# Kernel tuning notes

Measured on AMD Instinct MI355X. Metric: run time of the kernel, lower is better.

The kernel has to match this reference:

```python
"""Two layers of a causal hybrid decoder trunk with parallel head groups (Hymba-style).

Each layer:
  x -> x + W_out · concat[ A(h), B(h), C(h) ],  h = RMSNorm(x)
  x -> x + SwiGLU(RMSNorm(x))
where ONE combined input projection W_in produces every column consumed by the three mixers:
  A: chunked causal spatial-gating MLP (gMLP SGU, 128-position chunks, per-group 128x128 lower-triangular W_s)
  B: gated DeltaNet (short causal conv on q/k/v, L2-normed q/k, per-head decay, delta rule, chunked WY form)
  C: LongNet-style dilated sliding-window attention, branches (128,1),(512,4),(2048,16), keys gathered by stride,
     QK-norm, ALiBi, branch outputs combined by their softmax denominators.
Input  x: (BATCH, SEQ, D_MODEL) float32.  Output: (BATCH, SEQ, D_MODEL).
"""
import jax, jax.numpy as jnp
from jax import lax
import numpy as np

D_MODEL = 2048
BATCH = 8
SEQ = 2048
DEPTH = 2

HEAD_DIM = 128
A_GROUPS = 4
A_WIDTH = A_GROUPS * HEAD_DIM
A_CHUNK = 128
B_HEADS = 6
B_WIDTH = B_HEADS * HEAD_DIM
B_CONV = 4
B_CHUNK = 64
C_HEADS = 6
C_WIDTH = C_HEADS * HEAD_DIM
C_BRANCHES = ((128, 1), (512, 4), (2048, 16))
C_BLOCK = 128
MIX_WIDTH = A_WIDTH + B_WIDTH + C_WIDTH
FFN_HIDDEN = -(-8 * D_MODEL // (3 * 256)) * 256
IN_SIZES = (A_WIDTH, A_WIDTH,
            B_WIDTH, B_WIDTH, B_WIDTH, B_WIDTH, B_HEADS, B_HEADS,
            C_WIDTH, C_WIDTH, C_WIDTH)
IN_TOTAL = sum(IN_SIZES)
EPS = 1e-6


def rms_norm(x, g):
    xf = x.astype(jnp.float32)
    y = xf * lax.rsqrt(jnp.mean(xf * xf, axis=-1, keepdims=True) + EPS)
    return (y * g.astype(jnp.float32)).astype(x.dtype)


def l2_norm(x):
    return x * lax.rsqrt(jnp.sum(x * x, axis=-1, keepdims=True) + EPS)


def chunked_spatial_gating(u, v, sgu_g, w_s, b_s):
    bsz, s, _ = u.shape
    nc = s // A_CHUNK
    u = jax.nn.gelu(u)
    v = rms_norm(jax.nn.gelu(v).reshape(bsz, s, A_GROUPS, HEAD_DIM), sgu_g)
    v = v.reshape(bsz, nc, A_CHUNK, A_GROUPS, HEAD_DIM)
    causal = jnp.tril(jnp.ones((A_CHUNK, A_CHUNK), dtype=bool))
    w = jnp.where(causal[None], w_s, jnp.zeros_like(w_s)).astype(v.dtype)
    z = jnp.einsum('gij,bcjgd->bcigd', w, v) + b_s.T.astype(v.dtype)[None, None, :, :, None]
    return u * z.reshape(bsz, s, A_WIDTH)


def causal_depthwise_conv(x, w):
    k = w.shape[0]
    s = x.shape[1]
    xp = jnp.pad(x, ((0, 0), (k - 1, 0), (0, 0)))
    return sum(xp[:, j:j + s] * w[j].astype(x.dtype) for j in range(k))


def gated_delta_net(q, k, v, gate, beta_logit, a, conv_w, a_log, dt_bias, o_norm_g):
    bsz, s, _ = q.shape
    f32 = jnp.float32
    qkv = jax.nn.silu(causal_depthwise_conv(jnp.concatenate([q, k, v], axis=-1), conv_w))
    q, k, v = jnp.split(qkv, 3, axis=-1)
    to_heads = lambda t: t.reshape(bsz, s, B_HEADS, HEAD_DIM).transpose(0, 2, 1, 3).astype(f32)
    q = l2_norm(to_heads(q)) * (HEAD_DIM ** -0.5)
    k = l2_norm(to_heads(k))
    v = to_heads(v)
    beta = jax.nn.sigmoid(beta_logit.astype(f32)).transpose(0, 2, 1)
    g = (-jnp.exp(a_log.astype(f32))[None, None, :]
         * jax.nn.softplus(a.astype(f32) + dt_bias.astype(f32)[None, None, :])).transpose(0, 2, 1)
    nc = s // B_CHUNK
    chunk = lambda t: t.reshape(t.shape[:2] + (nc, B_CHUNK) + t.shape[3:])
    q, k, v, beta, g = map(chunk, (q, k, v, beta, g))
    g = jnp.cumsum(g, axis=-1)
    causal = jnp.tril(jnp.ones((B_CHUNK, B_CHUNK), dtype=bool))
    strict = jnp.tril(jnp.ones((B_CHUNK, B_CHUNK), dtype=bool), -1)
    gdiff = g[..., :, None] - g[..., None, :]
    decay_mat = jnp.exp(jnp.where(causal, gdiff, -jnp.inf))
    k_beta = k * beta[..., None]
    a_mat = jnp.einsum('bhnid,bhnjd->bhnij', k_beta, k) * jnp.where(strict, decay_mat, 0.0)
    m = a_mat + jnp.eye(B_CHUNK, dtype=f32)
    rhs = jnp.concatenate([v * beta[..., None], k_beta * jnp.exp(g)[..., None]], axis=-1)
    sol = lax.linalg.triangular_solve(m, rhs, left_side=True, lower=True, unit_diagonal=True)
    u_vals, w_keys = jnp.split(sol, 2, axis=-1)
    attn_intra = jnp.einsum('bhnid,bhnjd->bhnij', q, k) * decay_mat

    def step(state, xs):
        q_c, k_c, u_c, w_c, g_c, attn_c = xs
        v_new = u_c - jnp.einsum('bhik,bhkv->bhiv', w_c, state)
        o_c = (jnp.einsum('bhik,bhkv->bhiv', q_c * jnp.exp(g_c)[..., None], state)
               + jnp.einsum('bhij,bhjv->bhiv', attn_c, v_new))
        g_last = g_c[..., -1:]
        state = (state * jnp.exp(g_last)[..., None]
                 + jnp.einsum('bhik,bhiv->bhkv', k_c * jnp.exp(g_last - g_c)[..., None], v_new))
        return state, o_c

    xs = tuple(jnp.moveaxis(t, 2, 0) for t in (q, k, u_vals, w_keys, g, attn_intra))
    state0 = jnp.zeros((bsz, B_HEADS, HEAD_DIM, HEAD_DIM), f32)
    _, o = lax.scan(step, state0, xs)
    o = jnp.moveaxis(o, 0, 2).reshape(bsz, B_HEADS, s, HEAD_DIM).transpose(0, 2, 1, 3)
    gate = gate.reshape(bsz, s, B_HEADS, HEAD_DIM)
    y = rms_norm(o, o_norm_g) * jax.nn.silu(gate.astype(f32))
    return y.astype(gate.dtype).reshape(bsz, s, B_WIDTH)


def dilated_branch(q, k, v, slopes, window, dilation):
    bsz, s, h, hd = q.shape
    span = window // dilation
    seg = s // dilation
    nb = -(-seg // C_BLOCK)
    lp = nb * C_BLOCK

    def to_blocks(t):
        t = t.reshape(bsz, seg, dilation, h, hd)
        t = jnp.pad(t, ((0, 0), (0, lp - seg), (0, 0), (0, 0), (0, 0)))
        return t.reshape(bsz, nb, C_BLOCK, dilation, h, hd)

    qb, kb, vb = map(to_blocks, (q, k, v))
    prev = lambda t: jnp.pad(t, ((0, 0), (1, 0), (0, 0), (0, 0), (0, 0), (0, 0)))[:, :-1]
    kb = jnp.concatenate([prev(kb), kb], axis=2)
    vb = jnp.concatenate([prev(vb), vb], axis=2)
    scores = jnp.einsum('bnqrhd,bnkrhd->bnrhqk', qb, kb).astype(jnp.float32) * (hd ** -0.5)
    qi = jnp.arange(C_BLOCK)[:, None]
    kj = jnp.arange(2 * C_BLOCK)[None, :]
    delta = C_BLOCK + qi - kj
    in_band = (delta >= 0) & (delta <= span)
    key_exists = (jnp.arange(nb)[:, None, None] > 0) | (kj >= C_BLOCK)[None]
    mask = in_band[None] & key_exists
    bias = -slopes[:, None, None] * (delta * dilation).astype(jnp.float32)[None]
    sc = jnp.where(mask[None, :, None, None], scores + bias[None, None, None], -jnp.inf)
    mx = jnp.max(sc, axis=-1, keepdims=True)
    p = jnp.exp(sc - mx)
    den = jnp.sum(p, axis=-1, keepdims=True)
    out = jnp.einsum('bnrhqk,bnkrhd->bnqrhd', (p / den).astype(v.dtype), vb)
    lse = (mx + jnp.log(den))[..., 0]
    out = out.reshape(bsz, lp, dilation, h, hd)[:, :seg].reshape(bsz, s, h, hd)
    lse = lse.transpose(0, 1, 4, 2, 3).reshape(bsz, lp, dilation, h)[:, :seg].reshape(bsz, s, h)
    return out, lse


def dilated_attention(q, k, v, q_g, k_g, slopes):
    bsz, s, _ = q.shape
    to_heads = lambda t: t.reshape(bsz, s, C_HEADS, HEAD_DIM)
    q = rms_norm(to_heads(q), q_g)
    k = rms_norm(to_heads(k), k_g)
    v = to_heads(v)
    outs, lses = zip(*(dilated_branch(q, k, v, slopes, w, r) for (w, r) in C_BRANCHES))
    wts = jax.nn.softmax(jnp.stack(lses, axis=0), axis=0)
    out = jnp.sum(wts[..., None] * jnp.stack(outs, axis=0).astype(jnp.float32), axis=0)
    return out.astype(v.dtype).reshape(bsz, s, C_WIDTH)


def setup_inputs(seed: int = 0) -> dict:
    key = jax.random.key(seed)
    ks = jax.random.split(key, 16)
    f32 = jnp.float32
    nrm = lambda k, shape, scale: jax.random.normal(k, shape, f32) * scale
    gain = lambda k, shape: 1.0 + 0.02 * jax.random.normal(k, shape, f32)
    dt = jnp.exp(jax.random.uniform(ks[7], (DEPTH, B_HEADS), f32, np.log(1e-3), np.log(1e-1)))
    return {
        "x": jax.random.normal(ks[0], (BATCH, SEQ, D_MODEL), f32),
        "norm1_g": gain(ks[1], (DEPTH, D_MODEL)),
        "w_in": nrm(ks[2], (DEPTH, D_MODEL, IN_TOTAL), D_MODEL ** -0.5),
        "sgu_norm_g": gain(ks[3], (DEPTH, A_GROUPS, HEAD_DIM)),
        "w_spatial": nrm(ks[4], (DEPTH, A_GROUPS, A_CHUNK, A_CHUNK), A_CHUNK ** -0.5),
        "b_spatial": gain(ks[5], (DEPTH, A_GROUPS, A_CHUNK)),
        "conv_w": nrm(ks[6], (DEPTH, B_CONV, 3 * B_WIDTH), B_CONV ** -0.5),
        "a_log": jnp.log(jax.random.uniform(ks[8], (DEPTH, B_HEADS), f32, 1.0, 16.0)),
        "dt_bias": dt + jnp.log(-jnp.expm1(-dt)),
        "o_norm_g": gain(ks[9], (DEPTH, HEAD_DIM)),
        "q_norm_g": gain(ks[10], (DEPTH, HEAD_DIM)),
        "k_norm_g": gain(ks[11], (DEPTH, HEAD_DIM)),
        "w_out": nrm(ks[12], (DEPTH, MIX_WIDTH, D_MODEL), MIX_WIDTH ** -0.5),
        "norm2_g": gain(ks[13], (DEPTH, D_MODEL)),
        "w_gate_up": nrm(ks[14], (DEPTH, D_MODEL, 2 * FFN_HIDDEN), D_MODEL ** -0.5),
        "w_down": nrm(ks[15], (DEPTH, FFN_HIDDEN, D_MODEL), FFN_HIDDEN ** -0.5),
    }


def reference(x, norm1_g, w_in, sgu_norm_g, w_spatial, b_spatial, conv_w, a_log, dt_bias,
              o_norm_g, q_norm_g, k_norm_g, w_out, norm2_g, w_gate_up, w_down):
    slopes = jnp.exp2(-8.0 * (jnp.arange(C_HEADS, dtype=jnp.float32) + 1.0) / C_HEADS)
    offsets = np.cumsum(IN_SIZES)[:-1].tolist()
    for layer in range(DEPTH):
        h = rms_norm(x, norm1_g[layer])
        proj = jnp.einsum('bsd,de->bse', h, w_in[layer])
        (a_u, a_v, b_q, b_k, b_v, b_gate, b_beta, b_a, c_q, c_k, c_v) = jnp.split(proj, offsets, axis=-1)
        y_a = chunked_spatial_gating(a_u, a_v, sgu_norm_g[layer], w_spatial[layer], b_spatial[layer])
        y_b = gated_delta_net(b_q, b_k, b_v, b_gate, b_beta, b_a, conv_w[layer], a_log[layer],
                              dt_bias[layer], o_norm_g[layer])
        y_c = dilated_attention(c_q, c_k, c_v, q_norm_g[layer], k_norm_g[layer], slopes)
        mix = jnp.concatenate([y_a, y_b, y_c], axis=-1)
        x = x + jnp.einsum('bse,ed->bsd', mix, w_out[layer])
        h = rms_norm(x, norm2_g[layer])
        gt, up = jnp.split(jnp.einsum('bsd,df->bsf', h, w_gate_up[layer]), 2, axis=-1)
        x = x + jnp.einsum('bsf,fd->bsd', jax.nn.silu(gt) * up, w_down[layer])
    return x
```

## Files before the change

kernel.hip:

```cpp
#include <hip/hip_runtime.h>
#include <hip/hip_cooperative_groups.h>
#include <cstdio>
#include <cstdint>
namespace cg = cooperative_groups;
namespace pg8 {
#define PG8_LAS __attribute__((address_space(3)))
typedef unsigned short bf16_t;
typedef short bf16x8 __attribute__((ext_vector_type(8)));
typedef float f32x4 __attribute__((ext_vector_type(4)));
typedef unsigned u32x4 __attribute__((ext_vector_type(4)));
constexpr int BM = 256, BK = 64, HALF = 128, HTB = HALF * BK * 2  , STAGE_BYTES = 8 * HTB, NXCD = 8, WGM = 8;

__host__ __device__ __forceinline__ int lds_byte(int r, int c) { const int st = (r >> 4) * 2 + (c >> 5), rr = r & 15, cc = c & 31, ob = rr * 64 + cc * 2; return st * 1024 + (ob ^ (((ob >> 9) & 1) << 5)); }
__host__ __device__ __forceinline__ void stage_rc(int b, int& R, int& C) { const int st = b / 1024, sb = b % 1024, swz = sb ^ (((sb >> 9) & 1) << 5); R = (st >> 1) * 16 + swz / 64; C = (st & 1) * 32 + (swz % 64) / 2; }
__host__ __device__ __forceinline__ int perm32(int rho) { const int n = rho >> 4, i = rho & 15; return 8 * (i >> 2) + 4 * n + (i & 3); }

struct Unit { int pm, pn; };
struct Gemm { const bf16_t* A; const bf16_t* Bt; int M, N, K; };

struct StaticOrder {
    int nM, nN, nwg, G, c;
    __host__ __device__ void init(int M, int N, int G_, int c_) { nM = M / BM; nN = N / BM; nwg = nM * nN; G = G_; c = c_; }
    __host__ __device__ bool next(int i, Unit& u) const {
        const long L = (long)i * G + c; if (L >= nwg) return false;
// ... 55 lines not shown
#pragma unroll
                    for (int n = 0; n < 2; ++n) { const f32x4 b = *(const f32x4*)(base + off + bj * HALF + n * 16); *(f32x4*)(out + off + bj * HALF + n * 16) = b + acc[ai][bj][m][n]; } }
    }
};
__device__ __forceinline__ float silu_f(float g) { return g * __builtin_amdgcn_rcpf(1.0f + __expf(-g)); }
struct EpiSwiGLU {
    static constexpr bool PERM = true, AFTER_DRAIN = false;
    bf16_t* O; int ldo;
    __device__ __forceinline__ void operator()(const f32x4 (&acc)[2][2][4][2], const Unit& u, int wr, int wc, int fr, int fq) const {
        const int row0 = u.pm * BM + wr * 64 + fr; const int col0 = u.pn * HALF + wc * 32 + 8 * fq;
#pragma unroll
        for (int ai = 0; ai < 2; ++ai)
#pragma unroll
            for (int m = 0; m < 4; ++m) { bf16_t* rowp = O + (size_t)(row0 + ai * HALF + m * 16) * ldo + col0;
                const f32x4 g0 = acc[ai][0][m][0], g1 = acc[ai][0][m][1], u0 = acc[ai][1][m][0], u1 = acc[ai][1][m][1];
                u32x4 w; w.x = cvt_pk_bf16(silu_f(g0[0]) * u0[0], silu_f(g0[1]) * u0[1]); w.y = cvt_pk_bf16(silu_f(g0[2]) * u0[2], silu_f(g0[3]) * u0[3]);
                w.z = cvt_pk_bf16(silu_f(g1[0]) * u1[0], silu_f(g1[1]) * u1[1]); w.w = cvt_pk_bf16(silu_f(g1[2]) * u1[2], silu_f(g1[3]) * u1[3]);
                *(u32x4*)rowp = w; }
    }
};
template <class Epi, class Sched, bool ALIGN_EPI = false, bool SP2 = false>
__device__ __forceinline__ void gemm_phase(PG8_LAS unsigned char* lds, const Gemm g, const Sched& S, const Epi& E) {
    int tid_ = threadIdx.x; asm volatile("" : "+v"(tid_)); const int tid = tid_, wid = __builtin_amdgcn_readfirstlane(tid >> 6), lane = tid & 63, wr = wid >> 2, wc = wid & 3, fr = lane & 15, fq = lane >> 4;
    const int K = g.K, nt = K / BK;
    unsigned voffA[2], voffB[2];
#pragma unroll
    for (int i = 0; i < 2; ++i) { int R, C; stage_rc(tid * 16 + i * 8192, R, C); const int Rb = Epi::PERM ? ((R & ~31) + perm32(R & 31)) : R;
        voffA[i] = (unsigned)(R * K + C) * 2u; voffB[i] = (unsigned)(Rb * K + C) * 2u; }
    const size_t kstep = (size_t)(BK * 2);
    const size_t hstep = (size_t)HALF * K * 2;
// ... 126 lines not shown

constexpr size_t SZ_WIN = (size_t)NPROJ * DM * 2, SZ_WOUT = (size_t)DM * DM * 2, SZ_WGU = (size_t)2 * FF * DM * 2, SZ_WDN = (size_t)DM * FF * 2;
constexpr size_t SZ_WL = SZ_WIN + SZ_WOUT + SZ_WGU + SZ_WDN;
constexpr size_t WS_W = 0;
constexpr size_t WS_H = WS_W + DEPTH * SZ_WL;
constexpr size_t WS_PROJ = WS_H + (size_t)M * DM * 2;
constexpr size_t WS_BD = WS_PROJ + (size_t)M * NPROJ * 2;
constexpr size_t WS_DN = WS_BD + (size_t)M * 12 * 4;
constexpr int NCHUNK = NB * NH * 32;
constexpr size_t DN_WK = 0, DN_QG = 16384, DN_KDT = 32768, DN_UT = 49152, DN_ATT = 65536, DN_STRIDE = 73728;
constexpr size_t WS_GL = WS_DN + (size_t)NCHUNK * DN_STRIDE;
constexpr size_t WS_ODN = WS_GL + 8192;
constexpr size_t WS_OBR = WS_ODN + (size_t)M * 768 * 4;
constexpr size_t WS_LSE = WS_OBR + (size_t)3 * M * 768 * 2;
constexpr size_t WS_CTL = WS_LSE + (size_t)3 * M * 6 * 4;
constexpr size_t CTL_BYTES = 16384;
constexpr size_t WS_END = WS_CTL + CTL_BYTES;
constexpr int LDS_BYTES = 143360;
constexpr int NTHR = 512;
constexpr int NSCAN = 192;

DI unsigned pk2(float lo, float hi) { f32x2 v = {lo, hi}; bf16x2_t b = __builtin_convertvector(v, bf16x2_t); return __builtin_bit_cast(unsigned, b); }
DI float bflo(unsigned w) { return __uint_as_float(w << 16); }
DI float bfhi(unsigned w) { return __uint_as_float(w & 0xffff0000u); }
DI f32x4 mfma16(bf16x8 a, bf16x8 b, f32x4 c) { return __builtin_amdgcn_mfma_f32_16x16x32_bf16(a, b, c, 0, 0, 0); }
DI s16x4 tr4(const LAS unsigned char* p) { return __builtin_bit_cast(s16x4, __builtin_amdgcn_ds_read_tr16_b64_v4i16((LAS v4i16_t*)p)); }
DI bf16x8 tr_frag(const LAS unsigned char* p0, const LAS unsigned char* p1) { const s16x4 lo = tr4(p0), hi = tr4(p1); return __builtin_shufflevector(lo, hi, 0, 1, 2, 3, 4, 5, 6, 7); }
DI bf16x8 ld_frag(const LAS unsigned char* p) { return *(const LAS bf16x8*)p; }
DI void lds_barrier() { asm volatile("s_waitcnt lgkmcnt(0)" ::: "memory"); __builtin_amdgcn_s_barrier(); asm volatile("" ::: "memory"); }
DI int opaque(int x) { asm volatile("" : "+v"(x)); return x; }
DI float wave_sum(float v) {
#pragma unroll
    for (int o = 1; o < 64; o <<= 1) v += __shfl_xor(v, o);
    return v;
}
DI float sigmoid_f(float x) { return __builtin_amdgcn_rcpf(1.0f + __expf(-x)); }
DI float silu_f(float x) { return x * sigmoid_f(x); }
DI float gelu_tanh(float x) { const float u = 0.7978845608028654f * (x + 0.044715f * x * x * x); return x * sigmoid_f(2.0f * u); }
DI void unpack8(const u32x4 w, float* f) { f[0] = bflo(w.x); f[1] = bfhi(w.x); f[2] = bflo(w.y); f[3] = bfhi(w.y); f[4] = bflo(w.z); f[5] = bfhi(w.z); f[6] = bflo(w.w); f[7] = bfhi(w.w); }
DI u32x4 pack8(const float* f) { u32x4 w; w.x = pk2(f[0], f[1]); w.y = pk2(f[2], f[3]); w.z = pk2(f[4], f[5]); w.w = pk2(f[6], f[7]); return w; }
DI u32x2 pack4(const f32x4 v) { u32x2 w; w.x = pk2(v[0], v[1]); w.y = pk2(v[2], v[3]); return w; }

DI void transpose_item(const float* W, int K, int Nsrc, int src_col0, bf16* WT, int dst_row0, int k0, LAS float* scr, int lane) {
#pragma unroll 8
    for (int i = 0; i < 32; ++i) { const int kk = 2 * i + (lane >> 5); scr[kk * 33 + (lane & 31)] = W[(size_t)(k0 + kk) * Nsrc + src_col0 + (lane & 31)]; }
    asm volatile("s_waitcnt lgkmcnt(0)" ::: "memory");
    const int c = lane & 7;
#pragma unroll
    for (int j = 0; j < 4; ++j) { const int n = (lane >> 3) + 8 * j; const LAS float* s = scr + (8 * c) * 33 + n;
        u32x4 o; o.x = pk2(s[0 * 33], s[1 * 33]); o.y = pk2(s[2 * 33], s[3 * 33]); o.z = pk2(s[4 * 33], s[5 * 33]); o.w = pk2(s[6 * 33], s[7 * 33]);
        *(u32x4*)(WT + (size_t)(dst_row0 + n) * K + k0 + 8 * c) = o; }
    asm volatile("s_waitcnt lgkmcnt(0)" ::: "memory");
}
DI void weight_prep(const float* const* in, unsigned char* ws, LAS unsigned char* lds, int gw, int ngw, int wave, int lane) {
    LAS float* scr = (LAS float*)(lds + wave * 16384);
    constexpr int I_IN = (DM / 64) * (NPROJ / 32), I_OUT = (DM / 64) * (DM / 32), I_GU = (DM / 64) * (2 * FF / 32), I_DN = (FF / 64) * (DM / 32);
    constexpr int PER_L = I_IN + I_OUT + I_GU + I_DN;
    for (int it = gw; it < DEPTH * PER_L; it += ngw) {
        const int l = it / PER_L; int r = it % PER_L;
        unsigned char* wl = ws + WS_W + (size_t)l * SZ_WL;
// ... 122 lines not shown
    __syncthreads();
}
DI void sgu_item(int item, const bf16* proj, const float* sgu_g, const float* w_s, const float* b_s, bf16* mix, LAS unsigned char* lds, int tid0) {
    const int tid = opaque(tid0);
    const int g = item & 3, c = (item >> 2) & 15, b = item >> 6;
    const size_t row0 = (size_t)b * SEQ + c * 128;
    LAS unsigned char* Vimg = lds; LAS unsigned char* Wimg = lds + 128 * 272;
    {
        const int i = tid >> 2, p = tid & 3;
        const bf16* src = proj + (row0 + i) * NPROJ + C_AV + g * 128 + p * 32;
        float y[32]; float ss = 0.f;
#pragma unroll
        for (int e = 0; e < 4; ++e) { const u32x4 raw = *(const u32x4*)(src + 8 * e); unpack8(raw, y + 8 * e); }
#pragma unroll
        for (int e = 0; e < 32; ++e) { y[e] = gelu_tanh(y[e]); ss += y[e] * y[e]; }
        ss += __shfl_xor(ss, 1); ss += __shfl_xor(ss, 2);
        const float rs = __builtin_amdgcn_rsqf(ss * (1.0f / 128.0f) + EPS);
        const float* gg = sgu_g + g * 128 + p * 32;
#pragma unroll
        for (int e = 0; e < 4; ++e) { float t[8];
#pragma unroll
            for (int k = 0; k < 8; ++k) t[k] = y[8 * e + k] * rs * gg[8 * e + k];
            *(LAS u32x4*)(Vimg + i * 272 + p * 64 + e * 16) = pack8(t); }
        const float* wsrc = w_s + ((size_t)g * 128 + i) * 128 + p * 32;
#pragma unroll
        for (int e = 0; e < 4; ++e) { const f32x4 a = *(const f32x4*)(wsrc + 8 * e), bb = *(const f32x4*)(wsrc + 8 * e + 4); float t[8];
#pragma unroll
            for (int k = 0; k < 4; ++k) { t[k] = (p * 32 + 8 * e + k <= i) ? a[k] : 0.f; t[4 + k] = (p * 32 + 8 * e + 4 + k <= i) ? bb[k] : 0.f; }
            *(LAS u32x4*)(Wimg + i * 272 + p * 64 + e * 16) = pack8(t); }
    }
    __syncthreads();
// ... 36 lines not shown
        for (int e = 0; e < 8; ++e) kgv[e] = kg[piece * 8 + e];
        u32x4 kva[8], vva[8];
#pragma unroll
        for (int i = 0; i < 8; ++i) {
            const int row = (tid >> 4) + 32 * i, L = (n - 1) * 128 + row;
            kva[i] = (u32x4){0u, 0u, 0u, 0u}; vva[i] = (u32x4){0u, 0u, 0u, 0u};
            if (L >= 0) { const bf16* p = base + (size_t)(L * dil + rr) * NPROJ + piece * 8; kva[i] = *(const u32x4*)(p + C_CK); vva[i] = *(const u32x4*)(p + C_CV); }
        }
#pragma unroll
        for (int i = 0; i < 8; ++i) {
            const int row = (tid >> 4) + 32 * i;
            const u32x4 kv = kva[i], vv = vva[i];
            float kf[8]; unpack8(kv, kf); float ss = 0.f;
#pragma unroll
            for (int e = 0; e < 8; ++e) ss += kf[e] * kf[e];
            ss += __shfl_xor(ss, 1); ss += __shfl_xor(ss, 2); ss += __shfl_xor(ss, 4); ss += __shfl_xor(ss, 8);
            const float rs = __builtin_amdgcn_rsqf(ss * (1.0f / 128.0f) + EPS);
#pragma unroll
            for (int e = 0; e < 8; ++e) kf[e] = kf[e] * rs * kgv[e];
            *(LAS u32x4*)(Kimg + row * 272 + piece * 16) = pack8(kf);
            *(LAS u32x4*)(Vimg + row * 272 + piece * 16) = vv;
        }
    }
    const int w = tid >> 6, lane = tid & 63, r = lane & 15, q = lane >> 4;
    const int qi = 16 * w + r, tokq = (n * 128 + qi) * dil + rr;
    bf16x8 qf[4];
    {
        const bf16* qp = base + (size_t)tokq * NPROJ + C_CQ + 8 * q;
        float qv[32]; float ss = 0.f;
#pragma unroll
        for (int s = 0; s < 4; ++s) { const u32x4 raw = *(const u32x4*)(qp + 32 * s); unpack8(raw, qv + 8 * s); }
// ... 115 lines not shown
        const float sp = xx > 20.f ? xx : log1pf(expf(xx));
        float gs = -expf(a_log[h]) * sp;
#pragma unroll
        for (int o = 1; o < 64; o <<= 1) { const float t = __shfl_up(gs, o); if (lane >= o) gs += t; }
        G[lane] = gs; BETA[lane] = 1.0f / (1.0f + expf(-bl));
    }
    __syncthreads();
    {
        const int i = tid >> 3, p = tid & 7;
        const float gi = G[i], bi = BETA[i], eg = __expf(gi);
        float y[16];
        dn_conv16(xq, CW + 0 * 512 + 16 * p, y);
        { float ss = 0.f;
#pragma unroll
            for (int e = 0; e < 16; ++e) ss += y[e] * y[e];
            ss += __shfl_xor(ss, 1); ss += __shfl_xor(ss, 2); ss += __shfl_xor(ss, 4);
            const float rs = __builtin_amdgcn_rsqf(ss + EPS) * 0.08838834764831845f;
            float t[16], tg[16];
#pragma unroll
            for (int e = 0; e < 16; ++e) { t[e] = y[e] * rs; tg[e] = t[e] * eg; }
            *(LAS u32x4*)(Qimg + i * 272 + p * 32) = pack8(t); *(LAS u32x4*)(Qimg + i * 272 + p * 32 + 16) = pack8(t + 8);
            *(u32x4*)(dn + DN_QG + (i * 128 + 16 * p) * 2) = pack8(tg); *(u32x4*)(dn + DN_QG + (i * 128 + 16 * p + 8) * 2) = pack8(tg + 8); }
        dn_conv16(xk, CW + 1 * 512 + 16 * p, y);
        { float ss = 0.f;
#pragma unroll
            for (int e = 0; e < 16; ++e) ss += y[e] * y[e];
            ss += __shfl_xor(ss, 1); ss += __shfl_xor(ss, 2); ss += __shfl_xor(ss, 4);
            const float rs = __builtin_amdgcn_rsqf(ss + EPS);
            float t[16], tg[16];
#pragma unroll
            for (int e = 0; e < 16; ++e) { t[e] = y[e] * rs; tg[e] = t[e] * (bi * eg); }
            *(LAS u32x4*)(Kimg + i * 272 + p * 32) = pack8(t); *(LAS u32x4*)(Kimg + i * 272 + p * 32 + 16) = pack8(t + 8);
            *(LAS u32x4*)(KBG + i * 272 + p * 32) = pack8(tg); *(LAS u32x4*)(KBG + i * 272 + p * 32 + 16) = pack8(tg + 8); }
        dn_conv16(xv, CW + 2 * 512 + 16 * p, y);
        { float t[16];
#pragma unroll
            for (int e = 0; e < 16; ++e) t[e] = y[e] * bi;
            *(LAS u32x4*)(VB + i * 272 + p * 32) = pack8(t); *(LAS u32x4*)(VB + i * 272 + p * 32 + 16) = pack8(t + 8); }
    }
    __syncthreads();
    {
        const int it = w & 3;
// ... 76 lines not shown
#pragma unroll
            for (int ks = 0; ks < 2; ++ks) { const int ro = (32 * ks + 8 * q + (r >> 2)) * 272 + (16 * dt + 4 * (r & 3)) * 2;
                au = mfma16(tf[ks], tr_frag(VB + ro, VB + ro + 4 * 272), au);
                aw = mfma16(tr_frag(KBG + ro, KBG + ro + 4 * 272), tf[ks], aw); }
            *(u32x2*)(dn + DN_UT + ((16 * dt + r) * 64 + 16 * ct + 4 * q) * 2) = pack4(au);
            *(u32x2*)(dn + DN_WK + ((16 * ct + r) * 128 + 16 * dt + 4 * q) * 2) = pack4(aw);
            const s16x4 kv = tr4(Kimg + (16 * ct + 4 * q + (r >> 2)) * 272 + (16 * dt + 4 * (r & 3)) * 2);
            f32x4 kd;
#pragma unroll
            for (int jj = 0; jj < 4; ++jj) kd[jj] = __uint_as_float(((unsigned)(unsigned short)kv[jj]) << 16) * dk4[jj];
            *(u32x2*)(dn + DN_KDT + ((16 * dt + r) * 64 + 16 * ct + 4 * q) * 2) = pack4(kd); }
        if (tid == 0) gl_out[item] = expf(glast);
    }
    __syncthreads();
}
struct ScanOps { bf16x8 wf[4], qf[4], af[2], kf[2][2]; u32x2 uu; float g; };
DI void scan_load(ScanOps& o, const unsigned char* dn, const float* gl, int ci, int ct, int dvq, int dvt, int nt0, int r, int q) {
#pragma unroll
    for (int ks = 0; ks < 4; ++ks) { o.wf[ks] = *(const bf16x8*)(dn + DN_WK + ((16 * ct + r) * 128 + 32 * ks + 8 * q) * 2); o.qf[ks] = *(const bf16x8*)(dn + DN_QG + ((16 * ct + r) * 128 + 32 * ks + 8 * q) * 2); }
    o.uu = *(const u32x2*)(dn + DN_UT + ((dvq * 32 + 16 * dvt + r) * 64 + 16 * ct + 4 * q) * 2);
#pragma unroll
    for (int ks = 0; ks < 2; ++ks) o.af[ks] = *(const bf16x8*)(dn + DN_ATT + ((16 * ct + r) * 64 + 32 * ks + 8 * q) * 2);
#pragma unroll
    for (int e = 0; e < 2; ++e)
#pragma unroll
        for (int ks = 0; ks < 2; ++ks) o.kf[e][ks] = *(const bf16x8*)(dn + DN_KDT + ((16 * (nt0 + e) + r) * 64 + 32 * ks + 8 * q) * 2);
    o.g = gl[ci];
}
DI void scan_step(const ScanOps& c, f32x4 (&Sacc)[2], float* op, LAS unsigned char* Simg, LAS unsigned char* VNT, int ct, int dvt, int mt, int nt0, int r, int q) {
    f32x4 wsa = {0.f, 0.f, 0.f, 0.f}, qsa = {0.f, 0.f, 0.f, 0.f};
#pragma unroll
    for (int ks = 0; ks < 4; ++ks) { const LAS unsigned char* p0 = Simg + (32 * ks + 8 * q + (r >> 2)) * 80 + (16 * dvt + 4 * (r & 3)) * 2;
        const bf16x8 sf = tr_frag(p0, p0 + 4 * 80);
        wsa = mfma16(c.wf[ks], sf, wsa); qsa = mfma16(c.qf[ks], sf, qsa); }
    { const int dv = 16 * dvt + r; const u32x2 uu = c.uu;
      f32x4 vn; vn[0] = bflo(uu.x) - wsa[0]; vn[1] = bfhi(uu.x) - wsa[1]; vn[2] = bflo(uu.y) - wsa[2]; vn[3] = bfhi(uu.y) - wsa[3];
      *(LAS u32x2*)(VNT + dv * 144 + (16 * ct + 4 * q) * 2) = pack4(vn); }
    lds_barrier();
#pragma unroll
    for (int ks = 0; ks < 2; ++ks) qsa = mfma16(c.af[ks], ld_frag(VNT + (16 * dvt + r) * 144 + (32 * ks + 8 * q) * 2), qsa);
#pragma unroll
    for (int jj = 0; jj < 4; ++jj) op[(size_t)jj * 768] = qsa[jj];
    bf16x8 af2[2];
#pragma unroll
    for (int ks = 0; ks < 2; ++ks) af2[ks] = ld_frag(VNT + (16 * mt + r) * 144 + (32 * ks + 8 * q) * 2);
#pragma unroll
    for (int e = 0; e < 2; ++e) { Sacc[e] = Sacc[e] * c.g;
#pragma unroll
        for (int ks = 0; ks < 2; ++ks) Sacc[e] = mfma16(af2[ks], c.kf[e][ks], Sacc[e]);
        *(LAS u32x2*)(Simg + (16 * (nt0 + e) + r) * 80 + (16 * mt + 4 * q) * 2) = pack4(Sacc[e]); }
    lds_barrier();
}
DI void dn_scan_item(int item, const unsigned char* dnall, const float* gl, float* odn, LAS unsigned char* lds, int tid0) {
    const int tid = opaque(tid0);
    const int dvq = item & 3, bh = item >> 2, h = bh % NH, b = bh / NH;
    LAS unsigned char* Simg = lds; LAS unsigned char* VNT = lds + 10240;
    for (int u = tid; u < 10240 / 16; u += NTHR) *(LAS u32x4*)(Simg + u * 16) = (u32x4){0u, 0u, 0u, 0u};
    const int w = tid >> 6, lane = tid & 63, r = lane & 15, q = lane >> 4;
    const int ct = w >> 1, dvt = w & 1, mt = w & 1, nt0 = 2 * (w >> 1);
    f32x4 Sacc[2];
#pragma unroll
    for (int e = 0; e < 2; ++e) Sacc[e] = (f32x4){0.f, 0.f, 0.f, 0.f};
    const unsigned char* dn0 = dnall + (size_t)(bh * 32) * DN_STRIDE;
    float* op0 = odn + ((size_t)b * SEQ + 16 * ct + 4 * q) * 768 + h * 128 + dvq * 32 + 16 * dvt + r;
    ScanOps A, B;
    scan_load(A, dn0, gl, bh * 32, ct, dvq, dvt, nt0, r, q);
    __syncthreads();
#pragma unroll 1
    for (int n = 0; n < 32; n += 2) {
        scan_load(B, dn0 + (size_t)(n + 1) * DN_STRIDE, gl, bh * 32 + n + 1, ct, dvq, dvt, nt0, r, q);
        scan_step(A, Sacc, op0 + (size_t)(64 * n) * 768, Simg, VNT, ct, dvt, mt, nt0, r, q);
        const int n2 = (n + 2 < 32) ? n + 2 : 31;
        scan_load(A, dn0 + (size_t)n2 * DN_STRIDE, gl, bh * 32 + n2, ct, dvq, dvt, nt0, r, q);
        scan_step(B, Sacc, op0 + (size_t)(64 * (n + 1)) * 768, Simg, VNT, ct, dvt, mt, nt0, r, q);
    }
    __syncthreads();
}
DI void dn_gate_phase(const float* odn, const bf16* proj, const float* ong, bf16* mix, int gw, int ngw, int lane0) {
    const int lane = opaque(lane0);
    const int sub = lane >> 4, l16 = lane & 15;
    float gv[8];
#pragma unroll
    for (int e = 0; e < 8; ++e) gv[e] = ong[l16 * 8 + e];
    constexpr int UN = 4, NIT = M * NH / 4;
    for (int it0 = gw; it0 < NIT; it0 += ngw * UN) {
        f32x4 o0[UN], o1[UN]; u32x4 graw[UN]; int row[UN], hh[UN];
#pragma unroll
        for (int u = 0; u < UN; ++u) { int it = it0 + u * ngw; if (it >= NIT) it = NIT - 1; const int idx = it * 4 + sub; row[u] = idx / NH; hh[u] = idx % NH;
            const float* op = odn + (size_t)row[u] * 768 + hh[u] * 128 + l16 * 8; o0[u] = *(const f32x4*)op; o1[u] = *(const f32x4*)(op + 4);
            graw[u] = *(const u32x4*)(proj + (size_t)row[u] * NPROJ + C_BG + hh[u] * 128 + l16 * 8); }
#pragma unroll
        for (int u = 0; u < UN; ++u) {
            float ss = (o0[u][0] * o0[u][0] + o0[u][1] * o0[u][1]) + (o0[u][2] * o0[u][2] + o0[u][3] * o0[u][3]) + (o1[u][0] * o1[u][0] + o1[u][1] * o1[u][1]) + (o1[u][2] * o1[u][2] + o1[u][3] * o1[u][3]);
            ss += __shfl_xor(ss, 1); ss += __shfl_xor(ss, 2); ss += __shfl_xor(ss, 4); ss += __shfl_xor(ss, 8);
            const float rs = __builtin_amdgcn_rsqf(ss * (1.0f / 128.0f) + EPS);
            float gt[8]; unpack8(graw[u], gt);
            float y[8];
#pragma unroll
            for (int e = 0; e < 4; ++e) { y[e] = o0[u][e] * rs * gv[e] * silu_f(gt[e]); y[4 + e] = o1[u][e] * rs * gv[4 + e] * silu_f(gt[4 + e]); }
            if (it0 + u * ngw < NIT) *(u32x4*)(mix + (size_t)row[u] * DM + 512 + hh[u] * 128 + l16 * 8) = pack8(y);
        }
    }
}

struct Args { const float* in[16]; float* out; unsigned char* ws; };
#ifndef MK_SKIP_MIX
#define MK_SKIP_MIX 0
#endif
#ifndef REP_M1
// ... 6 lines not shown
#define REP_G13 1
#endif
__global__ void __launch_bounds__(NTHR, 2) hybrid_fwd(Args a) {
    extern __shared__ __attribute__((aligned(16))) unsigned char lds_raw[];
    LAS unsigned char* lds = (LAS unsigned char*)lds_raw;
    cg::grid_group grid = cg::this_grid();
    volatile LAS unsigned* bst = (volatile LAS unsigned*)(lds + LDS_BYTES - 64);
    if (threadIdx.x < 2) bst[threadIdx.x] = 0u;
    __syncthreads();
    const XcdBarrier xbar = xcd_barrier_post((unsigned*)(a.ws + WS_CTL), bst);
    const int tid = threadIdx.x, lane = tid & 63, wave = __builtin_amdgcn_readfirstlane(tid >> 6);
    const int G = gridDim.x, bx = blockIdx.x, gw = bx * 8 + wave, ngw = G * 8;
    unsigned char* ws = a.ws;
    bf16* Hb = (bf16*)(ws + WS_H); bf16* PROJ = (bf16*)(ws + WS_PROJ); float* BD = (float*)(ws + WS_BD); unsigned char* DN = ws + WS_DN; float* GL = (float*)(ws + WS_GL);
    float* ODN = (float*)(ws + WS_ODN); bf16* OBR = (bf16*)(ws + WS_OBR); float* LSE = (float*)(ws + WS_LSE);
    bf16* MIX = Hb; bf16* ACT = PROJ;

#ifdef EXTRA_SYNCS
    for (int es = 0; es < EXTRA_SYNCS; ++es) xcd_barrier(xbar);
#endif
    weight_prep(a.in, ws, lds, gw, ngw, wave, lane);
#ifdef REP_P0
    __syncthreads(); weight_prep(a.in, ws, lds, gw, ngw, wave, lane);
#endif
    __syncthreads();
    norm_phase(a.in[I_X], a.in[I_N1G], Hb, a.in[I_WIN], BD, lds, gw, ngw, tid, lane);
    grid.sync();
#ifndef REP_MASK
#define REP_MASK 0
#endif
    bool rep_done = false;
// ... 8 lines not shown
            pg8::EpiBf16<0> E{PROJ, NPROJ, nullptr, 0, 0, 1.f};
            pg8::gemm_phase<pg8::EpiBf16<0>, pg8::StaticOrder, true, true>(lds, g, S, E);
        } else if (ph == 2) {
#ifndef M1_REP_TYPE
#define M1_REP_TYPE -1
#endif
            for (int it = bx; it < 2304 + 1536 + 512; it += G)
            for (int rr = 0; rr < (((it < 2304) ? 0 : (it < 3840) ? 1 : 2) == M1_REP_TYPE ? 2 : 1); ++rr) {
                if (it < 2304) attn_item(it, PROJ, a.in[I_QNG] + l * HD, a.in[I_KNG] + l * HD, OBR, LSE, lds, tid);
                else if (it < 2304 + 1536) dn_prep_item(it - 2304, PROJ, BD, a.in[I_CONVW] + (size_t)l * 4 * 2304, a.in[I_ALOG] + l * NH, a.in[I_DTB] + l * NH, DN, GL, lds, tid);
                else sgu_item(it - 3840, PROJ, a.in[I_SGUG] + l * 512, a.in[I_WS] + (size_t)l * 4 * 128 * 128, a.in[I_BS] + l * 512, MIX, lds, tid);
            }
        } else if (ph == 3) {
            if (G > NSCAN) {
                if (bx < NSCAN) { const int xcd = bx & 7, slot = bx >> 3;
                    dn_scan_item(((xcd * 6 + (slot >> 2)) << 2) | (slot & 3), DN, GL, ODN, lds, tid); }
                else attn_combine(OBR, LSE, MIX, (bx - NSCAN) * NTHR + tid, (G - NSCAN) * NTHR);
            } else {
                for (int it = bx; it < NSCAN; it += G) { dn_scan_item(it, DN, GL, ODN, lds, tid); __syncthreads(); }
                attn_combine(OBR, LSE, MIX, bx * NTHR + tid, G * NTHR);
            }
        } else if (ph == 4) {
            dn_gate_phase(ODN, PROJ, a.in[I_ONG] + l * HD, MIX, gw, ngw, lane);
        } else if (ph == 5) {
            pg8::Gemm g{MIX, (const bf16*)(wl + SZ_WIN), M, DM, DM}; pg8::StaticOrder S; S.init(M, DM, G, bx);
            pg8::EpiResF32 E{(l == 0) ? a.in[I_X] : a.out, a.out, DM};
            pg8::gemm_phase<pg8::EpiResF32, pg8::StaticOrder, true, true>(lds, g, S, E);
        } else if (ph == 6) {
            norm_phase(a.out, a.in[I_N2G] + (size_t)l * DM, Hb, nullptr, nullptr, lds, gw, ngw, tid, lane);
        } else if (ph == 7) {
            pg8::Gemm g{Hb, (const bf16*)(wl + SZ_WIN + SZ_WOUT), M, 2 * FF, DM}; pg8::StaticOrder S; S.init(M, 2 * FF, G, bx);
            pg8::EpiSwiGLU E{ACT, FF};
// ... 32 lines not shown
```

Before: 4.033 ms.

## Stream DeltaNet scan operands into LDS via async global-to-LDS DMA ring

The chunked DeltaNet scan now double-buffers each chunk's W, Q, K, attention and U operands into a swizzled LDS ring using global_load_lds_dwordx4, replacing the per-thread register prefetch. It also preloads the decay gates into LDS and swaps several shuffle-xor reductions for DPP-based sums. New fused-norm epilogue structs (residual plus sum-of-squares, and SwiGLU with row rsqrt) and a gain-scaled transpose option are added but not wired into the main loop yet. The DMA path depends on careful vmcnt waits and adds LDS pressure.

```diff
diff --git a/kernel.hip b/kernel.hip
--- a/kernel.hip
+++ b/kernel.hip
@@ -93,6 +93,43 @@
 #pragma unroll
             for (int m = 0; m < 4; ++m) { bf16_t* rowp = O + (size_t)(row0 + ai * HALF + m * 16) * ldo + col0;
                 const f32x4 g0 = acc[ai][0][m][0], g1 = acc[ai][0][m][1], u0 = acc[ai][1][m][0], u1 = acc[ai][1][m][1];
+                u32x4 w; w.x = cvt_pk_bf16(silu_f(g0[0]) * u0[0], silu_f(g0[1]) * u0[1]); w.y = cvt_pk_bf16(silu_f(g0[2]) * u0[2], silu_f(g0[3]) * u0[3]);
+                w.z = cvt_pk_bf16(silu_f(g1[0]) * u1[0], silu_f(g1[1]) * u1[1]); w.w = cvt_pk_bf16(silu_f(g1[2]) * u1[2], silu_f(g1[3]) * u1[3]);
+                *(u32x4*)rowp = w; }
+    }
+};
+
+typedef unsigned u32x2 __attribute__((ext_vector_type(2)));
+struct EpiResF32N {
+    static constexpr bool PERM = false, AFTER_DRAIN = false;
+    const float* base; float* out; int ldc; bf16_t* xb; float* ss;
+    __device__ __forceinline__ void operator()(const f32x4 (&acc)[2][2][4][2], const Unit& u, int wr, int wc, int fr, int fq) const {
+        const int row0 = u.pm * BM + wr * 64 + fr; const int col0 = u.pn * BM + wc * 32 + 4 * fq;
+#pragma unroll
+        for (int ai = 0; ai < 2; ++ai)
+#pragma unroll
+            for (int m = 0; m < 4; ++m) { const int row = row0 + ai * HALF + m * 16; const size_t off = (size_t)row * ldc + col0; float q = 0.f;
+#pragma unroll
+                for (int bj = 0; bj < 2; ++bj)
+#pragma unroll
+                    for (int n = 0; n < 2; ++n) { const f32x4 b = *(const f32x4*)(base + off + bj * HALF + n * 16); const f32x4 v = b + acc[ai][bj][m][n];
+                        *(f32x4*)(out + off + bj * HALF + n * 16) = v; q += (v[0] * v[0] + v[1] * v[1]) + (v[2] * v[2] + v[3] * v[3]);
+                        u32x2 w; w.x = cvt_pk_bf16(v[0], v[1]); w.y = cvt_pk_bf16(v[2], v[3]); *(u32x2*)(xb + off + bj * HALF + n * 16) = w; }
+                q += __shfl_xor(q, 16); q += __shfl_xor(q, 32);
+                if (fq == 0) unsafeAtomicAdd(ss + row, q); }
+    }
+};
+struct EpiSwiGLUN {
+    static constexpr bool PERM = true, AFTER_DRAIN = false;
+    bf16_t* O; int ldo; const float* ss; float inv_d, eps;
+    __device__ __forceinline__ void operator()(const f32x4 (&acc)[2][2][4][2], const Unit& u, int wr, int wc, int fr, int fq) const {
+        const int row0 = u.pm * BM + wr * 64 + fr; const int col0 = u.pn * HALF + wc * 32 + 8 * fq;
+#pragma unroll
+        for (int ai = 0; ai < 2; ++ai)
+#pragma unroll
+            for (int m = 0; m < 4; ++m) { const int row = row0 + ai * HALF + m * 16; bf16_t* rowp = O + (size_t)row * ldo + col0;
+                const float r = __builtin_amdgcn_rsqf(ss[row] * inv_d + eps);
+                const f32x4 g0 = acc[ai][0][m][0] * r, g1 = acc[ai][0][m][1] * r, u0 = acc[ai][1][m][0] * r, u1 = acc[ai][1][m][1] * r;
                 u32x4 w; w.x = cvt_pk_bf16(silu_f(g0[0]) * u0[0], silu_f(g0[1]) * u0[1]); w.y = cvt_pk_bf16(silu_f(g0[2]) * u0[2], silu_f(g0[3]) * u0[3]);
                 w.z = cvt_pk_bf16(silu_f(g1[0]) * u1[0], silu_f(g1[1]) * u1[1]); w.w = cvt_pk_bf16(silu_f(g1[2]) * u1[2], silu_f(g1[3]) * u1[3]);
                 *(u32x4*)rowp = w; }
@@ -249,7 +286,8 @@
 constexpr size_t WS_OBR = WS_ODN + (size_t)M * 768 * 4;
 constexpr size_t WS_LSE = WS_OBR + (size_t)3 * M * 768 * 2;
 constexpr size_t WS_CTL = WS_LSE + (size_t)3 * M * 6 * 4;
-constexpr size_t CTL_BYTES = 16384;
+constexpr size_t CTL_BYTES = 16384 + (size_t)DEPTH * M * 4;
+constexpr size_t WS_SS = WS_CTL + 16384;
 constexpr size_t WS_END = WS_CTL + CTL_BYTES;
 constexpr int LDS_BYTES = 143360;
 constexpr int NTHR = 512;
@@ -269,6 +307,10 @@
     for (int o = 1; o < 64; o <<= 1) v += __shfl_xor(v, o);
     return v;
 }
+template <int CTRL> DI float dpp_f(float v) { return __builtin_bit_cast(float, __builtin_amdgcn_update_dpp(0, __builtin_bit_cast(int, v), CTRL, 0xf, 0xf, true)); }
+DI float sum4(float v) { v += dpp_f<0xB1>(v); v += dpp_f<0x4E>(v); return v; }
+DI float sum8(float v) { v = sum4(v); v += dpp_f<0x141>(v); return v; }
+DI float sum16(float v) { v = sum8(v); v += dpp_f<0x140>(v); return v; }
 DI float sigmoid_f(float x) { return __builtin_amdgcn_rcpf(1.0f + __expf(-x)); }
 DI float silu_f(float x) { return x * sigmoid_f(x); }
 DI float gelu_tanh(float x) { const float u = 0.7978845608028654f * (x + 0.044715f * x * x * x); return x * sigmoid_f(2.0f * u); }
@@ -276,9 +318,9 @@
 DI u32x4 pack8(const float* f) { u32x4 w; w.x = pk2(f[0], f[1]); w.y = pk2(f[2], f[3]); w.z = pk2(f[4], f[5]); w.w = pk2(f[6], f[7]); return w; }
 DI u32x2 pack4(const f32x4 v) { u32x2 w; w.x = pk2(v[0], v[1]); w.y = pk2(v[2], v[3]); return w; }
 
-DI void transpose_item(const float* W, int K, int Nsrc, int src_col0, bf16* WT, int dst_row0, int k0, LAS float* scr, int lane) {
+DI void transpose_item(const float* W, int K, int Nsrc, int src_col0, bf16* WT, int dst_row0, int k0, LAS float* scr, int lane, const float* gk = nullptr) {
 #pragma unroll 8
-    for (int i = 0; i < 32; ++i) { const int kk = 2 * i + (lane >> 5); scr[kk * 33 + (lane & 31)] = W[(size_t)(k0 + kk) * Nsrc + src_col0 + (lane & 31)]; }
+    for (int i = 0; i < 32; ++i) { const int kk = 2 * i + (lane >> 5); float v = W[(size_t)(k0 + kk) * Nsrc + src_col0 + (lane & 31)]; if (gk) v *= gk[k0 + kk]; scr[kk * 33 + (lane & 31)] = v; }
     asm volatile("s_waitcnt lgkmcnt(0)" ::: "memory");
     const int c = lane & 7;
 #pragma unroll
@@ -431,7 +473,7 @@
         for (int e = 0; e < 4; ++e) { const u32x4 raw = *(const u32x4*)(src + 8 * e); unpack8(raw, y + 8 * e); }
 #pragma unroll
         for (int e = 0; e < 32; ++e) { y[e] = gelu_tanh(y[e]); ss += y[e] * y[e]; }
-        ss += __shfl_xor(ss, 1); ss += __shfl_xor(ss, 2);
+        ss = sum4(ss);
         const float rs = __builtin_amdgcn_rsqf(ss * (1.0f / 128.0f) + EPS);
         const float* gg = sgu_g + g * 128 + p * 32;
 #pragma unroll
@@ -498,7 +540,7 @@
             float kf[8]; unpack8(kv, kf); float ss = 0.f;
 #pragma unroll
             for (int e = 0; e < 8; ++e) ss += kf[e] * kf[e];
-            ss += __shfl_xor(ss, 1); ss += __shfl_xor(ss, 2); ss += __shfl_xor(ss, 4); ss += __shfl_xor(ss, 8);
+            ss = sum16(ss);
             const float rs = __builtin_amdgcn_rsqf(ss * (1.0f / 128.0f) + EPS);
 #pragma unroll
             for (int e = 0; e < 8; ++e) kf[e] = kf[e] * rs * kgv[e];
@@ -644,7 +686,7 @@
         { float ss = 0.f;
 #pragma unroll
             for (int e = 0; e < 16; ++e) ss += y[e] * y[e];
-            ss += __shfl_xor(ss, 1); ss += __shfl_xor(ss, 2); ss += __shfl_xor(ss, 4);
+            ss = sum8(ss);
             const float rs = __builtin_amdgcn_rsqf(ss + EPS) * 0.08838834764831845f;
             float t[16], tg[16];
 #pragma unroll
@@ -655,7 +697,7 @@
         { float ss = 0.f;
 #pragma unroll
             for (int e = 0; e < 16; ++e) ss += y[e] * y[e];
-            ss += __shfl_xor(ss, 1); ss += __shfl_xor(ss, 2); ss += __shfl_xor(ss, 4);
+            ss = sum8(ss);
             const float rs = __builtin_amdgcn_rsqf(ss + EPS);
             float t[16], tg[16];
 #pragma unroll
@@ -762,66 +804,72 @@
     }
     __syncthreads();
 }
-struct ScanOps { bf16x8 wf[4], qf[4], af[2], kf[2][2]; u32x2 uu; float g; };
-DI void scan_load(ScanOps& o, const unsigned char* dn, const float* gl, int ci, int ct, int dvq, int dvt, int nt0, int r, int q) {
-#pragma unroll
-    for (int ks = 0; ks < 4; ++ks) { o.wf[ks] = *(const bf16x8*)(dn + DN_WK + ((16 * ct + r) * 128 + 32 * ks + 8 * q) * 2); o.qf[ks] = *(const bf16x8*)(dn + DN_QG + ((16 * ct + r) * 128 + 32 * ks + 8 * q) * 2); }
-    o.uu = *(const u32x2*)(dn + DN_UT + ((dvq * 32 + 16 * dvt + r) * 64 + 16 * ct + 4 * q) * 2);
-#pragma unroll
-    for (int ks = 0; ks < 2; ++ks) o.af[ks] = *(const bf16x8*)(dn + DN_ATT + ((16 * ct + r) * 64 + 32 * ks + 8 * q) * 2);
-#pragma unroll
-    for (int e = 0; e < 2; ++e)
-#pragma unroll
-        for (int ks = 0; ks < 2; ++ks) o.kf[e][ks] = *(const bf16x8*)(dn + DN_KDT + ((16 * (nt0 + e) + r) * 64 + 32 * ks + 8 * q) * 2);
-    o.g = gl[ci];
-}
-DI void scan_step(const ScanOps& c, f32x4 (&Sacc)[2], float* op, LAS unsigned char* Simg, LAS unsigned char* VNT, int ct, int dvt, int mt, int nt0, int r, int q) {
+constexpr int SC_W = 0, SC_Q = 16384, SC_K = 32768, SC_A = 49152, SC_U = 57344, SC_SLOT = 61440, SC_RING = 16384;
+DI void glds16(const void* gsrc, unsigned lds_dst) { unsigned keep;
+    asm volatile("s_mov_b32 %0, m0\n\ts_mov_b32 m0, %2\n\ts_nop 0\n\tglobal_load_lds_dwordx4 %1, off\n\ts_mov_b32 m0, %0" : "=&s"(keep) : "v"(gsrc), "s"(lds_dst) : "memory"); }
+DI void scan_dma(const unsigned char* dn, const unsigned (&goff)[8], LAS unsigned char* slot, int w) {
+#pragma unroll
+    for (int j = 0; j < 8; ++j) { const int k = w + 8 * j;
+        if (k < 60) glds16(dn + goff[j], (unsigned)(size_t)(slot + k * 1024)); }
+}
+DI void scan_step(const LAS unsigned char* sl, float g, f32x4 (&Sacc)[2], float* op, LAS unsigned char* Simg, LAS unsigned char* VNT, int ct, int dvt, int mt, int nt0, int r, int q) {
     f32x4 wsa = {0.f, 0.f, 0.f, 0.f}, qsa = {0.f, 0.f, 0.f, 0.f};
+    const int rowc = 16 * ct + r;
 #pragma unroll
     for (int ks = 0; ks < 4; ++ks) { const LAS unsigned char* p0 = Simg + (32 * ks + 8 * q + (r >> 2)) * 80 + (16 * dvt + 4 * (r & 3)) * 2;
         const bf16x8 sf = tr_frag(p0, p0 + 4 * 80);
-        wsa = mfma16(c.wf[ks], sf, wsa); qsa = mfma16(c.qf[ks], sf, qsa); }
-    { const int dv = 16 * dvt + r; const u32x2 uu = c.uu;
+        const int ph = ((4 * ks + q) ^ r) * 16;
+        wsa = mfma16(ld_frag(sl + SC_W + rowc * 256 + ph), sf, wsa); qsa = mfma16(ld_frag(sl + SC_Q + rowc * 256 + ph), sf, qsa); }
+    { const int dv = 16 * dvt + r;
+      const u32x2 uu = *(const LAS u32x2*)(sl + SC_U + dv * 128 + (((2 * ct + (q >> 1)) ^ (r & 7)) * 16) + (q & 1) * 8);
       f32x4 vn; vn[0] = bflo(uu.x) - wsa[0]; vn[1] = bfhi(uu.x) - wsa[1]; vn[2] = bflo(uu.y) - wsa[2]; vn[3] = bfhi(uu.y) - wsa[3];
       *(LAS u32x2*)(VNT + dv * 144 + (16 * ct + 4 * q) * 2) = pack4(vn); }
     lds_barrier();
 #pragma unroll
-    for (int ks = 0; ks < 2; ++ks) qsa = mfma16(c.af[ks], ld_frag(VNT + (16 * dvt + r) * 144 + (32 * ks + 8 * q) * 2), qsa);
+    for (int ks = 0; ks < 2; ++ks) qsa = mfma16(ld_frag(sl + SC_A + rowc * 128 + (((4 * ks + q) ^ (r & 7)) * 16)), ld_frag(VNT + (16 * dvt + r) * 144 + (32 * ks + 8 * q) * 2), qsa);
 #pragma unroll
     for (int jj = 0; jj < 4; ++jj) op[(size_t)jj * 768] = qsa[jj];
     bf16x8 af2[2];
 #pragma unroll
     for (int ks = 0; ks < 2; ++ks) af2[ks] = ld_frag(VNT + (16 * mt + r) * 144 + (32 * ks + 8 * q) * 2);
 #pragma unroll
-    for (int e = 0; e < 2; ++e) { Sacc[e] = Sacc[e] * c.g;
-#pragma unroll
-        for (int ks = 0; ks < 2; ++ks) Sacc[e] = mfma16(af2[ks], c.kf[e][ks], Sacc[e]);
+    for (int e = 0; e < 2; ++e) { Sacc[e] = Sacc[e] * g;
+#pragma unroll
+        for (int ks = 0; ks < 2; ++ks) Sacc[e] = mfma16(af2[ks], ld_frag(sl + SC_K + (16 * (nt0 + e) + r) * 128 + (((4 * ks + q) ^ (r & 7)) * 16)), Sacc[e]);
         *(LAS u32x2*)(Simg + (16 * (nt0 + e) + r) * 80 + (16 * mt + 4 * q) * 2) = pack4(Sacc[e]); }
+    asm volatile("s_waitcnt vmcnt(4)" ::: "memory");
     lds_barrier();
 }
 DI void dn_scan_item(int item, const unsigned char* dnall, const float* gl, float* odn, LAS unsigned char* lds, int tid0) {
     const int tid = opaque(tid0);
     const int dvq = item & 3, bh = item >> 2, h = bh % NH, b = bh / NH;
-    LAS unsigned char* Simg = lds; LAS unsigned char* VNT = lds + 10240;
+    LAS unsigned char* Simg = lds; LAS unsigned char* VNT = lds + 10240; LAS float* Gl = (LAS float*)(lds + 15360);
+    LAS unsigned char* ring = lds + SC_RING;
     for (int u = tid; u < 10240 / 16; u += NTHR) *(LAS u32x4*)(Simg + u * 16) = (u32x4){0u, 0u, 0u, 0u};
-    const int w = tid >> 6, lane = tid & 63, r = lane & 15, q = lane >> 4;
+    if (tid < 32) Gl[tid] = gl[bh * 32 + tid];
+    const int w = __builtin_amdgcn_readfirstlane(tid >> 6), lane = tid & 63, r = lane & 15, q = lane >> 4;
     const int ct = w >> 1, dvt = w & 1, mt = w & 1, nt0 = 2 * (w >> 1);
+    unsigned goff[8];
+#pragma unroll
+    for (int j = 0; j < 8; ++j) { const int k = w + 8 * j;
+        if (k < 32) { const int row = 4 * (k & 15) + (lane >> 4), pc = (lane & 15) ^ (row & 15); goff[j] = (unsigned)((k < 16 ? DN_WK : DN_QG) + row * 256 + pc * 16); }
+        else { const int k0 = k < 48 ? 32 : k < 56 ? 48 : 56; const int row = 8 * (k - k0) + (lane >> 3), pc = (lane & 7) ^ (row & 7);
+               goff[j] = (unsigned)((k < 48 ? DN_KDT : k < 56 ? DN_ATT : DN_UT + (size_t)dvq * 4096) + row * 128 + pc * 16); } }
     f32x4 Sacc[2];
 #pragma unroll
     for (int e = 0; e < 2; ++e) Sacc[e] = (f32x4){0.f, 0.f, 0.f, 0.f};
     const unsigned char* dn0 = dnall + (size_t)(bh * 32) * DN_STRIDE;
     float* op0 = odn + ((size_t)b * SEQ + 16 * ct + 4 * q) * 768 + h * 128 + dvq * 32 + 16 * dvt + r;
-    ScanOps A, B;
-    scan_load(A, dn0, gl, bh * 32, ct, dvq, dvt, nt0, r, q);
+    scan_dma(dn0, goff, ring, w);
+    asm volatile("s_waitcnt vmcnt(0)" ::: "memory");
     __syncthreads();
 #pragma unroll 1
-    for (int n = 0; n < 32; n += 2) {
-        scan_load(B, dn0 + (size_t)(n + 1) * DN_STRIDE, gl, bh * 32 + n + 1, ct, dvq, dvt, nt0, r, q);
-        scan_step(A, Sacc, op0 + (size_t)(64 * n) * 768, Simg, VNT, ct, dvt, mt, nt0, r, q);
-        const int n2 = (n + 2 < 32) ? n + 2 : 31;
-        scan_load(A, dn0 + (size_t)n2 * DN_STRIDE, gl, bh * 32 + n2, ct, dvq, dvt, nt0, r, q);
-        scan_step(B, Sacc, op0 + (size_t)(64 * (n + 1)) * 768, Simg, VNT, ct, dvt, mt, nt0, r, q);
-    }
+    for (int n = 0; n < 32; ++n) {
+        const int nn = (n + 1 < 32) ? n + 1 : 31;
+        scan_dma(dn0 + (size_t)nn * DN_STRIDE, goff, ring + ((n + 1) & 1) * SC_SLOT, w);
+        scan_step(ring + (n & 1) * SC_SLOT, Gl[n], Sacc, op0 + (size_t)(64 * n) * 768, Simg, VNT, ct, dvt, mt, nt0, r, q);
+    }
+    asm volatile("s_waitcnt vmcnt(0)" ::: "memory");
     __syncthreads();
 }
 DI void dn_gate_phase(const float* odn, const bf16* proj, const float* ong, bf16* mix, int gw, int ngw, int lane0) {
@@ -840,7 +888,7 @@
 #pragma unroll
         for (int u = 0; u < UN; ++u) {
             float ss = (o0[u][0] * o0[u][0] + o0[u][1] * o0[u][1]) + (o0[u][2] * o0[u][2] + o0[u][3] * o0[u][3]) + (o1[u][0] * o1[u][0] + o1[u][1] * o1[u][1]) + (o1[u][2] * o1[u][2] + o1[u][3] * o1[u][3]);
-            ss += __shfl_xor(ss, 1); ss += __shfl_xor(ss, 2); ss += __shfl_xor(ss, 4); ss += __shfl_xor(ss, 8);
+            ss = sum16(ss);
             const float rs = __builtin_amdgcn_rsqf(ss * (1.0f / 128.0f) + EPS);
             float gt[8]; unpack8(graw[u], gt);
             float y[8];
@@ -877,7 +925,7 @@
     unsigned char* ws = a.ws;
     bf16* Hb = (bf16*)(ws + WS_H); bf16* PROJ = (bf16*)(ws + WS_PROJ); float* BD = (float*)(ws + WS_BD); unsigned char* DN = ws + WS_DN; float* GL = (float*)(ws + WS_GL);
     float* ODN = (float*)(ws + WS_ODN); bf16* OBR = (bf16*)(ws + WS_OBR); float* LSE = (float*)(ws + WS_LSE);
-    bf16* MIX = Hb; bf16* ACT = PROJ;
+    bf16* MIX = Hb; bf16* ACT = PROJ; bf16* XB = (bf16*)DN; float* SS = (float*)(ws + WS_SS);
 
 #ifdef EXTRA_SYNCS
     for (int es = 0; es < EXTRA_SYNCS; ++es) xcd_barrier(xbar);
@@ -916,8 +964,14 @@
         } else if (ph == 3) {
             if (G > NSCAN) {
                 if (bx < NSCAN) { const int xcd = bx & 7, slot = bx >> 3;
+#ifndef M2_REP_SCAN
+#define M2_REP_SCAN 1
+#endif
+#ifndef M2_REP_COMB
+#define M2_REP_COMB 1
+#endif
                     dn_scan_item(((xcd * 6 + (slot >> 2)) << 2) | (slot & 3), DN, GL, ODN, lds, tid); }
-                else attn_combine(OBR, LSE, MIX, (bx - NSCAN) * NTHR + tid, (G - NSCAN) * NTHR);
+                else for (int rr = 0; rr < M2_REP_COMB; ++rr) attn_combine(OBR, LSE, MIX, (bx - NSCAN) * NTHR + tid, (G - NSCAN) * NTHR);
             } else {
                 for (int it = bx; it < NSCAN; it += G) { dn_scan_item(it, DN, GL, ODN, lds, tid); __syncthreads(); }
                 attn_combine(OBR, LSE, MIX, bx * NTHR + tid, G * NTHR);
```

Result: faster. 3.859 ms (-4.3%).
